# Optimization experiments

Measured on AMD Instinct MI355X. Metric: run time of the kernel, lower is better.

## Reference

```python
"""Hybrid diffusion-backbone layer (post-norm DeepNorm, adaLN conditioning, parallel head groups).

Each layer splits its mixing width into two parallel head groups that read the same
adaLN-modulated normalised input through ONE combined input projection:
  * Fourier group (FNet style): real part of the 2-D DFT over (positions, group channels),
    4 channel groups of 64 channels each,
  * retention group (RetNet style): 6 heads, multi-scale exponential decay, chunkwise-recurrent
    form, bidirectional (forward scan + backward scan with separate learned decays, summed),
    axial 2-D rotary on latent q/k, per-head RMS group norm and swish output gate.
Group outputs are concatenated and mapped by ONE output projection. Channel mixer: dense SwiGLU.
Post-norm: x <- LayerNorm(alpha * x + gate * sublayer(modulate(LN(x)))).
Context tokens are an un-noised prefix through the same weights, modulated by c_ctx; they only
read context; latent retention scans start from the final context scan state of each direction.

Inputs:  x (BATCH, SEQ, D_MODEL), c (BATCH, D_MODEL), ctx (BATCH, CTX_LEN, D_MODEL), c_ctx (D_MODEL,),
         per-layer weights stacked on a leading DEPTH axis.
Output:  latent stream (BATCH, SEQ, D_MODEL).
"""
import jax, jax.numpy as jnp
from jax import lax

D_MODEL = 1024
BATCH = 16
SEQ = 2048
DEPTH = 1

GRID_W = 64
CTX_LEN = 256
FOURIER_WIDTH = D_MODEL // 4
FOURIER_GROUPS = 4
FOURIER_GROUP_DIM = FOURIER_WIDTH // FOURIER_GROUPS
RET_WIDTH = D_MODEL - FOURIER_WIDTH
RET_HEADS = 6
RET_V_DIM = RET_WIDTH // RET_HEADS
RET_QK_DIM = RET_V_DIM // 2
RET_QK_WIDTH = RET_HEADS * RET_QK_DIM
RET_CHUNK = 128
ROPE_BASE = 10000.0
D_FF = -(-8 * D_MODEL // (3 * 256)) * 256
PROJ_WIDTH = FOURIER_WIDTH + 2 * RET_QK_WIDTH + 2 * RET_WIDTH
LN_EPS = 1e-6
DEEPNORM_ALPHA = (2.0 * DEPTH) ** 0.25
DEEPNORM_BETA = (8.0 * DEPTH) ** -0.25


F32 = jnp.float32


def layer_norm(x, g=None, b=None):
    x32 = x.astype(F32)
    mu = jnp.mean(x32, axis=-1, keepdims=True)
    var = jnp.mean(jnp.square(x32 - mu), axis=-1, keepdims=True)
    y = (x32 - mu) * lax.rsqrt(var + LN_EPS)
    if g is not None:
        y = y * g.astype(F32) + b.astype(F32)
    return y.astype(x.dtype)


def modulate(xn, shift, scale):
    return xn * (1.0 + scale) + shift


def rope_1d(x, pos):
    nf = x.shape[-1] // 2
    freqs = ROPE_BASE ** (-jnp.arange(nf, dtype=F32) / nf)
    ang = pos[:, None] * freqs[None, :]
    cos = jnp.cos(ang)[None, :, None, :]
    sin = jnp.sin(ang)[None, :, None, :]
    x32 = x.astype(F32)
    x1, x2 = x32[..., :nf], x32[..., nf:]
    return jnp.concatenate([x1 * cos - x2 * sin, x1 * sin + x2 * cos], axis=-1).astype(x.dtype)


def axial_rope(x, row_pos, col_pos):
    half = x.shape[-1] // 2
    return jnp.concatenate([rope_1d(x[..., :half], row_pos), rope_1d(x[..., half:], col_pos)], axis=-1)


def chunk_retention(q, k, v, log_gamma, state0, strict):
    """Chunkwise-recurrent retention in scan order.
    q, k: (B, N, H, dk); v: (B, N, H, dv); log_gamma: (H,) f32; state0: (B, H, dk, dv) f32.
    strict=True drops the diagonal (token reading itself) so two directions do not double count.
    Returns outputs (B, N, H, dv) f32 and final state (B, H, dk, dv) f32."""
    B, N, H, dk = q.shape
    dv = v.shape[-1]
    nC = N // RET_CHUNK
    idx = jnp.arange(RET_CHUNK, dtype=F32)
    diff = idx[:, None] - idx[None, :]
    mask = (diff > 0) if strict else (diff >= 0)
    safe = jnp.where(mask, diff, 0.0)
    decay_inner = jnp.where(mask[None], jnp.exp(log_gamma[:, None, None] * safe[None]), 0.0)
    xi = jnp.exp(log_gamma[:, None] * (idx[None, :] + 1.0))
    zeta = jnp.exp(log_gamma[:, None] * (RET_CHUNK - 1.0 - idx[None, :]))
    g_chunk = jnp.exp(log_gamma * RET_CHUNK)

    def to_chunks(t, d):
        return t.astype(F32).reshape(B, nC, RET_CHUNK, H, d).transpose(1, 0, 3, 2, 4)

    qc, kc, vc = to_chunks(q, dk), to_chunks(k, dk), to_chunks(v, dv)

    def step(state, inp):
        qi, ki, vi = inp
        scores = jnp.einsum('bhcd,bhld->bhcl', qi, ki) * decay_inner[None]
        inner = jnp.einsum('bhcl,bhle->bhce', scores, vi)
        cross = jnp.einsum('bhcd,bhde->bhce', qi, state) * xi[None, :, :, None]
        new_state = g_chunk[None, :, None, None] * state + jnp.einsum(
            'bhld,bhle->bhde', ki * zeta[None, :, :, None], vi)
        return new_state, inner + cross

    final, out = lax.scan(step, state0, (qc, kc, vc))
    out = out.transpose(1, 0, 3, 2, 4).reshape(B, N, H, dv)
    return out, final


def bidirectional_retention(q, k, v, lg_f, lg_b, state_f, state_b):
    rev = lambda t: jnp.flip(t, axis=1)
    y_f, fin_f = chunk_retention(q, k, v, lg_f, state_f, False)
    y_b, fin_b = chunk_retention(rev(q), rev(k), rev(v), lg_b, state_b, True)
    return y_f + rev(y_b), fin_f, fin_b


def mixer_inputs(u, w_in):
    p = u @ w_in
    f, q, k, v, g = jnp.split(p, [FOURIER_WIDTH, FOURIER_WIDTH + RET_QK_WIDTH,
                                  FOURIER_WIDTH + 2 * RET_QK_WIDTH,
                                  FOURIER_WIDTH + 2 * RET_QK_WIDTH + RET_WIDTH], axis=-1)
    B, N = u.shape[0], u.shape[1]
    q = q.reshape(B, N, RET_HEADS, RET_QK_DIM)
    k = k.reshape(B, N, RET_HEADS, RET_QK_DIM) * (RET_QK_DIM ** -0.5)
    v = v.reshape(B, N, RET_HEADS, RET_V_DIM)
    return f, q, k, v, g


def fourier_mix(f):
    B, N, _ = f.shape
    fg = f.reshape(B, N, FOURIER_GROUPS, FOURIER_GROUP_DIM).astype(F32)
    out = jnp.fft.fft2(fg, axes=(1, 3), norm="ortho").real
    return out.reshape(B, N, FOURIER_WIDTH).astype(f.dtype)


def gated_group_norm(y, g):
    B, N = y.shape[0], y.shape[1]
    y = y * lax.rsqrt(jnp.mean(jnp.square(y), axis=-1, keepdims=True) + LN_EPS)
    return (y.reshape(B, N, RET_WIDTH) * jax.nn.silu(g.astype(F32))).astype(g.dtype)


def swiglu(u, wg, wu, wd):
    return (jax.nn.silu(u @ wg) * (u @ wu)) @ wd


def setup_inputs(seed: int = 0) -> dict:
    key = jax.random.key(seed)
    ks = jax.random.split(key, 16)
    nrm = lambda k, shape, s: jax.random.normal(k, shape, F32) * s
    h = jnp.arange(RET_HEADS, dtype=F32)
    p = 2.0 ** (-5.0 - h)
    decay_logit = jnp.log((1.0 - p) / p)
    return {
        "x": nrm(ks[0], (BATCH, SEQ, D_MODEL), 1.0),
        "c": nrm(ks[1], (BATCH, D_MODEL), 1.0),
        "ctx": nrm(ks[2], (BATCH, CTX_LEN, D_MODEL), 1.0),
        "c_ctx": nrm(ks[3], (D_MODEL,), 1.0),
        "w_mod": nrm(ks[4], (DEPTH, D_MODEL, 6 * D_MODEL), 0.5 * D_MODEL ** -0.5),
        "b_mod": nrm(ks[5], (DEPTH, 6 * D_MODEL), 0.01),
        "w_in": nrm(ks[6], (DEPTH, D_MODEL, PROJ_WIDTH), D_MODEL ** -0.5),
        "w_out": nrm(ks[7], (DEPTH, D_MODEL, D_MODEL), DEEPNORM_BETA * D_MODEL ** -0.5),
        "decay_fwd": decay_logit[None, :] + nrm(ks[8], (DEPTH, RET_HEADS), 0.1),
        "decay_bwd": decay_logit[None, :] + nrm(ks[9], (DEPTH, RET_HEADS), 0.1),
        "ln1_g": 1.0 + nrm(ks[10], (DEPTH, D_MODEL), 0.02),
        "ln1_b": nrm(ks[11], (DEPTH, D_MODEL), 0.02),
        "w_ffn_gate": nrm(ks[12], (DEPTH, D_MODEL, D_FF), D_MODEL ** -0.5),
        "w_ffn_up": nrm(ks[13], (DEPTH, D_MODEL, D_FF), D_MODEL ** -0.5),
        "w_ffn_down": nrm(ks[14], (DEPTH, D_FF, D_MODEL), DEEPNORM_BETA * D_FF ** -0.5),
        "ln2_g": 1.0 + nrm(ks[15], (DEPTH, D_MODEL), 0.02),
        "ln2_b": nrm(jax.random.fold_in(ks[15], 1), (DEPTH, D_MODEL), 0.02),
    }


def reference(x, c, ctx, c_ctx, w_mod, b_mod, w_in, w_out, decay_fwd, decay_bwd,
              ln1_g, ln1_b, w_ffn_gate, w_ffn_up, w_ffn_down, ln2_g, ln2_b):
    B, N, _ = x.shape
    rows = N // GRID_W
    row_pos = jnp.repeat(jnp.arange(rows), GRID_W).astype(F32)
    col_pos = jnp.tile(jnp.arange(GRID_W), rows).astype(F32)
    state0 = jnp.zeros((B, RET_HEADS, RET_QK_DIM, RET_V_DIM), F32)

    for l in range(DEPTH):
        last = l == DEPTH - 1
        mod_x = jax.nn.silu(c) @ w_mod[l] + b_mod[l]
        mod_c = jax.nn.silu(c_ctx) @ w_mod[l] + b_mod[l]
        sh1, sc1, gt1, sh2, sc2, gt2 = jnp.split(mod_x[:, None, :], 6, axis=-1)
        csh1, csc1, cgt1, csh2, csc2, cgt2 = jnp.split(mod_c[None, None, :], 6, axis=-1)
        lg_f = jax.nn.log_sigmoid(decay_fwd[l].astype(F32))
        lg_b = jax.nn.log_sigmoid(decay_bwd[l].astype(F32))

        uc = modulate(layer_norm(ctx), csh1, csc1)
        fc, qc, kc, vc, gc = mixer_inputs(uc, w_in[l])
        yc, st_f, st_b = bidirectional_retention(qc, kc, vc, lg_f, lg_b, state0, state0)

        u = modulate(layer_norm(x), sh1, sc1)
        f, q, k, v, g = mixer_inputs(u, w_in[l])
        q = axial_rope(q, row_pos, col_pos)
        k = axial_rope(k, row_pos, col_pos)
        y, _, _ = bidirectional_retention(q, k, v, lg_f, lg_b, st_f, st_b)
        mix = jnp.concatenate([fourier_mix(f), gated_group_norm(y, g)], axis=-1) @ w_out[l]
        x = layer_norm(DEEPNORM_ALPHA * x + gt1 * mix, ln1_g[l], ln1_b[l])
        u2 = modulate(layer_norm(x), sh2, sc2)
        x = layer_norm(DEEPNORM_ALPHA * x + gt2 * swiglu(u2, w_ffn_gate[l], w_ffn_up[l], w_ffn_down[l]),
                       ln2_g[l], ln2_b[l])

        if not last:
            mix_c = jnp.concatenate([fourier_mix(fc), gated_group_norm(yc, gc)], axis=-1) @ w_out[l]
            ctx = layer_norm(DEEPNORM_ALPHA * ctx + cgt1 * mix_c, ln1_g[l], ln1_b[l])
            uc2 = modulate(layer_norm(ctx), csh2, csc2)
            ctx = layer_norm(DEEPNORM_ALPHA * ctx + cgt2 * swiglu(uc2, w_ffn_gate[l], w_ffn_up[l], w_ffn_down[l]),
                             ln2_g[l], ln2_b[l])

    return x
```

## Files before the change

kernel.hip:

```cpp
#include <hip/hip_runtime.h>
#include <hip/hip_cooperative_groups.h>
#include <cstdio>
#include <cstdint>
namespace cg = cooperative_groups;
namespace pg8 {
#define PG8_LAS __attribute__((address_space(3)))
typedef unsigned short bf16_t;
typedef short bf16x8 __attribute__((ext_vector_type(8)));
typedef float f32x4 __attribute__((ext_vector_type(4)));
typedef unsigned u32x4 __attribute__((ext_vector_type(4)));
constexpr int BM = 256, BK = 64, HALF = 128, HTB = HALF * BK * 2  , STAGE_BYTES = 8 * HTB, NXCD = 8, WGM = 8;

__host__ __device__ __forceinline__ int lds_byte(int r, int c) { const int st = (r >> 4) * 2 + (c >> 5), rr = r & 15, cc = c & 31, ob = rr * 64 + cc * 2; return st * 1024 + (ob ^ (((ob >> 9) & 1) << 5)); }
__host__ __device__ __forceinline__ void stage_rc(int b, int& R, int& C) { const int st = b / 1024, sb = b % 1024, swz = sb ^ (((sb >> 9) & 1) << 5); R = (st >> 1) * 16 + swz / 64; C = (st & 1) * 32 + (swz % 64) / 2; }
__host__ __device__ __forceinline__ int perm32(int rho) { const int n = rho >> 4, i = rho & 15; return 8 * (i >> 2) + 4 * n + (i & 3); }

struct Unit { int pm, pn; };
struct Gemm { const bf16_t* A; const bf16_t* Bt; int M, N, K; };

struct StaticOrder {
    int nM, nN, nwg, G, c;
    __host__ __device__ void init(int M, int N, int G_, int c_) { nM = M / BM; nN = N / BM; nwg = nM * nN; G = G_; c = c_; }
    __host__ __device__ bool next(int i, Unit& u) const {
        const long L = (long)i * G + c; if (L >= nwg) return false;
        int wgid = (int)L; { const int q = nwg / NXCD, r = nwg % NXCD, xcd = wgid % NXCD, off = wgid / NXCD; wgid = (xcd < r ? xcd * (q + 1) : r * (q + 1) + (xcd - r) * q) + off; }
        const int nig = WGM * nN, gid = wgid / nig, fm = gid * WGM, gsz = (nM - fm) < WGM ? (nM - fm) : WGM;
        u.pm = fm + ((wgid % nig) % gsz); u.pn = (wgid % nig) / gsz; return true;
    }
    __device__ __forceinline__ void a_ready(const Unit&) const {}
    __device__ __forceinline__ void done(const Unit&) const {}
};
__device__ __forceinline__ unsigned cvt_pk_bf16(float lo, float hi) { unsigned r; asm volatile("v_cvt_pk_bf16_f32 %0, %1, %2" : "=v"(r) : "v"(lo), "v"(hi)); return r; }
typedef float f32x2 __attribute__((ext_vector_type(2)));
template <class Epi, class Sched, bool ALIGN_EPI = false, bool SP2 = false>
__device__ __forceinline__ void gemm_phase(PG8_LAS unsigned char* lds, const Gemm g, const Sched& S, const Epi& E) {
    const int tid = threadIdx.x, wid = __builtin_amdgcn_readfirstlane(tid >> 6), lane = tid & 63, wr = wid >> 2, wc = wid & 3, fr = lane & 15, fq = lane >> 4;
    const int K = g.K, nt = K / BK;
    unsigned voffA[2], voffB[2];
#pragma unroll
    for (int i = 0; i < 2; ++i) { int R, C; stage_rc(tid * 16 + i * 8192, R, C); const int Rb = Epi::PERM ? ((R & ~31) + perm32(R & 31)) : R;
        voffA[i] = (unsigned)(R * K + C) * 2u; voffB[i] = (unsigned)(Rb * K + C) * 2u; }
    const size_t kstep = (size_t)(BK * 2);
    const size_t hstep = (size_t)HALF * K * 2;
    const size_t tstep = 2 * hstep;
    const unsigned ldsw = (unsigned)wid * 1024u;
    const int aoff = lds_byte(wr * 64 + fr, fq * 8), boff = lds_byte(wc * 32 + fr, fq * 8);
#define PG8_SA(b, h) (((b) * 2 + (h)) * HTB)
#define PG8_SB(b, h) ((4 + (b) * 2 + (h)) * HTB)
#define PG8_STAGE(bufoff, gbase, voff) do { _Pragma("unroll") for (int _i = 0; _i < 2; ++_i) \
        __builtin_amdgcn_global_load_lds((const unsigned*)((const char*)(gbase) + (voff)[_i]), (PG8_LAS unsigned*)(lds + (bufoff) + ldsw + _i * 8192), 16, 0, 0); } while (0)
#define PG8_LDA(dst, b, h) do { _Pragma("unroll") for (int m = 0; m < 4; ++m) _Pragma("unroll") for (int k = 0; k < 2; ++k) dst[m][k] = *(const PG8_LAS bf16x8*)(lds + PG8_SA(b, h) + aoff + m * 2048 + k * 1024); } while (0)
#define PG8_LDB(dst, b, h) do { _Pragma("unroll") for (int n = 0; n < 2; ++n) _Pragma("unroll") for (int k = 0; k < 2; ++k) dst[n][k] = *(const PG8_LAS bf16x8*)(lds + PG8_SB(b, h) + boff + n * 2048 + k * 1024); } while (0)
#define PG8_MMA(ai, bj, At, Bt) do { __builtin_amdgcn_s_setprio(1); _Pragma("unroll") for (int m = 0; m < 4; ++m) _Pragma("unroll") for (int n = 0; n < 2; ++n) _Pragma("unroll") for (int k = 0; k < 2; ++k) \
        acc[ai][bj][m][n] = __builtin_amdgcn_mfma_f32_16x16x32_bf16(Bt[n][k], At[m][k], acc[ai][bj][m][n], 0, 0, 0); __builtin_amdgcn_s_setprio(0); } while (0)
#define PG8_WAIT_V(n) asm volatile("s_waitcnt vmcnt(" #n ")" ::: "memory")
#define PG8_WAIT_L(n) asm volatile("s_waitcnt lgkmcnt(" #n ")" ::: "memory")
#define PG8_BAR __builtin_amdgcn_s_barrier()
#define PG8_SCHED __builtin_amdgcn_sched_barrier(0)
    Unit cur, nxt; int ui = 0;
    if (!S.next(0, cur)) return;
    f32x4 acc[2][2][4][2];
#pragma unroll
    for (int a = 0; a < 2; ++a)
#pragma unroll
        for (int b = 0; b < 2; ++b)
#pragma unroll
            for (int m = 0; m < 4; ++m)
#pragma unroll
                for (int n = 0; n < 2; ++n) acc[a][b][m][n] = (f32x4){0.f, 0.f, 0.f, 0.f};
    bf16x8 At[4][2], B0[2][2], B1[2][2];
    const char* cA = (const char*)g.A + (size_t)cur.pm * tstep; const char* cB = (const char*)g.Bt + (size_t)cur.pn * tstep;
    S.a_ready(cur);
    if constexpr (SP2) {
        PG8_STAGE(PG8_SB(0, 0), cB, voffB); PG8_STAGE(PG8_SB(0, 1), cB + hstep, voffB); PG8_STAGE(PG8_SA(0, 0), cA, voffA); PG8_STAGE(PG8_SA(0, 1), cA + hstep, voffA);
        if (wr == 1) PG8_BAR;
        PG8_WAIT_V(2); PG8_BAR;
        PG8_STAGE(PG8_SB(1, 0), cB + kstep, voffB); PG8_STAGE(PG8_SA(1, 0), cA + kstep, voffA); PG8_STAGE(PG8_SB(1, 1), cB + hstep + kstep, voffB);
        PG8_WAIT_V(6); PG8_BAR;
    } else {
        PG8_STAGE(PG8_SB(0, 0), cB, voffB); PG8_STAGE(PG8_SA(0, 0), cA, voffA); PG8_STAGE(PG8_SB(0, 1), cB + hstep, voffB); PG8_STAGE(PG8_SA(0, 1), cA + hstep, voffA);
        if (wr == 1) PG8_BAR;
        PG8_WAIT_V(4); PG8_BAR;
        PG8_STAGE(PG8_SB(1, 0), cB + kstep, voffB); PG8_STAGE(PG8_SA(1, 0), cA + kstep, voffA); PG8_STAGE(PG8_SB(1, 1), cB + hstep + kstep, voffB);
        PG8_WAIT_V(6); PG8_BAR;
    }
    for (;;) {
        const bool has_next = S.next(ui + 1, nxt);
        const char* nA = has_next ? (const char*)g.A + (size_t)nxt.pm * tstep : cA; const char* nB = has_next ? (const char*)g.Bt + (size_t)nxt.pn * tstep : cB;
        for (int t = 0; t < nt; t += 2) {
            const bool last = (t == nt - 2);
            const char* a1 = cA + (size_t)(t + 1) * kstep;
            const char* a2 = last ? nA : cA + (size_t)(t + 2) * kstep; const char* b2 = last ? nB : cB + (size_t)(t + 2) * kstep;
            const char* a3 = a2 + kstep; const char* b3 = b2 + kstep;
            if (last && has_next) S.a_ready(nxt);
            if constexpr (SP2) {
            PG8_LDB(B0, 0, 0); PG8_LDB(B1, 0, 1); PG8_SCHED; PG8_LDA(At, 0, 0); PG8_STAGE(PG8_SA(1, 1), a1 + hstep, voffA);
            PG8_WAIT_V(8); PG8_WAIT_L(0); PG8_BAR; PG8_MMA(0, 0, At, B0); PG8_MMA(0, 1, At, B1); PG8_BAR; PG8_SCHED;
            PG8_LDA(At, 0, 1); PG8_STAGE(PG8_SB(0, 0), b2, voffB); PG8_STAGE(PG8_SB(0, 1), b2 + hstep, voffB); PG8_STAGE(PG8_SA(0, 0), a2, voffA);
            PG8_WAIT_V(8); PG8_WAIT_L(0); PG8_BAR; PG8_MMA(1, 0, At, B0); PG8_MMA(1, 1, At, B1); PG8_BAR; PG8_SCHED;
            PG8_LDB(B0, 1, 0); PG8_LDB(B1, 1, 1); PG8_SCHED; PG8_LDA(At, 1, 0); PG8_STAGE(PG8_SA(0, 1), a2 + hstep, voffA);
            PG8_WAIT_V(8); PG8_WAIT_L(0); PG8_BAR; PG8_MMA(0, 0, At, B0); PG8_MMA(0, 1, At, B1); PG8_BAR; PG8_SCHED;
            PG8_LDA(At, 1, 1); PG8_STAGE(PG8_SB(1, 0), b3, voffB); PG8_STAGE(PG8_SB(1, 1), b3 + hstep, voffB); PG8_STAGE(PG8_SA(1, 0), a3, voffA);
            PG8_WAIT_V(8); PG8_WAIT_L(0); PG8_BAR; PG8_MMA(1, 0, At, B0); PG8_MMA(1, 1, At, B1); PG8_BAR; PG8_SCHED;
            } else {
            PG8_LDB(B0, 0, 0); PG8_SCHED; PG8_LDA(At, 0, 0); PG8_STAGE(PG8_SA(1, 1), a1 + hstep, voffA);
            PG8_WAIT_L(8); PG8_BAR; PG8_WAIT_L(0); PG8_MMA(0, 0, At, B0); PG8_BAR; PG8_SCHED;
            PG8_LDB(B1, 0, 1); PG8_STAGE(PG8_SB(0, 0), b2, voffB);
            PG8_BAR; PG8_WAIT_L(0); PG8_MMA(0, 1, At, B1); PG8_BAR;
            PG8_LDA(At, 0, 1); PG8_STAGE(PG8_SA(0, 0), a2, voffA);
            PG8_BAR; PG8_WAIT_L(0); PG8_MMA(1, 0, At, B0); PG8_BAR; PG8_SCHED;
            PG8_STAGE(PG8_SB(0, 1), b2 + hstep, voffB);
            PG8_WAIT_V(6); PG8_BAR; PG8_MMA(1, 1, At, B1); PG8_BAR;
            PG8_LDB(B0, 1, 0); PG8_SCHED; PG8_LDA(At, 1, 0); PG8_STAGE(PG8_SA(0, 1), a2 + hstep, voffA);
            PG8_WAIT_L(8); PG8_BAR; PG8_WAIT_L(0); PG8_MMA(0, 0, At, B0); PG8_BAR; PG8_SCHED;
            PG8_LDB(B1, 1, 1); PG8_STAGE(PG8_SB(1, 0), b3, voffB);
            PG8_BAR; PG8_WAIT_L(0); PG8_MMA(0, 1, At, B1); PG8_BAR;
            PG8_LDA(At, 1, 1); PG8_STAGE(PG8_SA(1, 0), a3, voffA);
            PG8_BAR; PG8_WAIT_L(0); PG8_MMA(1, 0, At, B0); PG8_BAR; PG8_SCHED;
            PG8_STAGE(PG8_SB(1, 1), b3 + hstep, voffB);
            PG8_WAIT_V(6); PG8_BAR; PG8_MMA(1, 1, At, B1); PG8_BAR;
            }
        }
        if constexpr (ALIGN_EPI) { if (wr == 0) PG8_BAR; }
        if constexpr (!Epi::AFTER_DRAIN) { E(acc, cur, wr, wc, fr, fq); S.done(cur); }
        if (!has_next) break;
#pragma unroll
        for (int a = 0; a < 2; ++a)
#pragma unroll
            for (int b = 0; b < 2; ++b)
#pragma unroll
                for (int m = 0; m < 4; ++m)
#pragma unroll
                    for (int n = 0; n < 2; ++n) acc[a][b][m][n] = (f32x4){0.f, 0.f, 0.f, 0.f};
        cur = nxt; cA = nA; cB = nB; ++ui;
        if constexpr (ALIGN_EPI) { if (wr == 1) PG8_BAR; }
    }
    PG8_WAIT_V(0);
    if constexpr (!ALIGN_EPI) { if (wr == 0) PG8_BAR; }
    PG8_BAR;
    if constexpr (Epi::AFTER_DRAIN) { E.fused(acc, cur, wr, wc, fr, fq, lds, wid, lane); S.done(cur); }
#undef PG8_SA
#undef PG8_SB
#undef PG8_STAGE
#undef PG8_LDA
#undef PG8_LDB
#undef PG8_MMA
#undef PG8_WAIT_V
#undef PG8_WAIT_L
#undef PG8_BAR
#undef PG8_SCHED
}
}

#define LAS __attribute__((address_space(3)))
typedef unsigned short bf16_t;
typedef short bf16x8 __attribute__((ext_vector_type(8)));
typedef float f32x4 __attribute__((ext_vector_type(4)));
typedef unsigned u32x4 __attribute__((ext_vector_type(4)));
typedef unsigned u32x2 __attribute__((ext_vector_type(2)));

constexpr int T_LAT = 32768, T_ALL = 36864, DM = 1024, NP = 2816, DFF = 2816, NMOD = 6144, MIXW = 1280;
constexpr float ALPHA = 1.189207115002721f, LN_EPS = 1e-6f;
constexpr int LDS_BYTES = 147456;
constexpr int NTHREADS = 512;
constexpr size_t OFF_MOD = 4096;
constexpr size_t OFF_ROPE = OFF_MOD + (size_t)17 * NMOD * 4;
constexpr size_t OFF_BTIN = OFF_ROPE + 8192;
constexpr size_t OFF_BTOUT = OFF_BTIN + (size_t)NP * DM * 2;
constexpr size_t OFF_BTGU = OFF_BTOUT + (size_t)DM * MIXW * 2;
constexpr size_t OFF_BTD = OFF_BTGU + (size_t)2 * DFF * DM * 2;
constexpr size_t OFF_DFT = OFF_BTD + (size_t)DM * DFF * 2;
constexpr size_t OFF_U = OFF_DFT + (size_t)4096 * 2048 * 2;
constexpr size_t OFF_P = OFF_U + (size_t)T_ALL * DM * 2;
constexpr size_t OFF_ST = OFF_P + (size_t)T_ALL * NP * 2;
constexpr size_t OFF_SBF = OFF_ST + (size_t)1728 * 2 * 8192 * 4;
constexpr size_t WS_END = OFF_SBF + (size_t)1536 * 2 * 8192 * 2;

struct Params { const float* in[17]; float* out; unsigned char* ws; };
enum { I_X = 0, I_C, I_CTX, I_CCTX, I_WMOD, I_BMOD, I_WIN, I_WOUT, I_DF, I_DB, I_L1G, I_L1B, I_WG, I_WU, I_WD, I_L2G, I_L2B };

__device__ __forceinline__ float bf2f(unsigned v) { return __uint_as_float(v << 16); }
__device__ __forceinline__ unsigned pk2(float lo, float hi) { return pg8::cvt_pk_bf16(lo, hi); }
__device__ __forceinline__ float silu_f(float x) { return x * __builtin_amdgcn_rcpf(1.f + __expf(-x)); }
__device__ __forceinline__ float wave_sum(float v) {
#pragma unroll
    for (int o = 1; o < 64; o <<= 1) v += __shfl_xor(v, o);
    return v;
}
__device__ __forceinline__ float logsig(float x) { return fminf(x, 0.f) - log1pf(expf(-fabsf(x))); }
__device__ __forceinline__ bf16x8 lds_frag(const LAS bf16_t* p) { return *(const LAS bf16x8*)p; }
#define MFMA16(X, Y, ACC) __builtin_amdgcn_mfma_f32_16x16x32_bf16((X), (Y), (ACC), 0, 0, 0)

__device__ __forceinline__ void conv_tile(const float* W, int ldw, int ks0, int c0, int permtype, float scale, bf16_t* dst, int ldd, int j0, int kk0, LAS float* S, int tid) {
#pragma unroll
    for (int i = 0; i < 8; ++i) { const int idx = tid + 512 * i, r = idx >> 6, c = idx & 63; S[r * 65 + c] = W[(size_t)(ks0 + r) * ldw + c0 + c]; }
    __syncthreads();
    const int s = tid >> 3, ch = tid & 7; const int cs = (s & 32) + (permtype ? pg8::perm32(s & 31) : (s & 31));
    float v[8];
#pragma unroll
    for (int i = 0; i < 8; ++i) v[i] = S[(8 * ch + i) * 65 + cs] * scale;
    u32x4 o; o.x = pk2(v[0], v[1]); o.y = pk2(v[2], v[3]); o.z = pk2(v[4], v[5]); o.w = pk2(v[6], v[7]);
    *(u32x4*)(dst + (size_t)(j0 + s) * ldd + kk0 + 8 * ch) = o;
    __syncthreads();
}
__device__ __forceinline__ void fold_tile(const float* Win, int g, int kc, bf16_t* BtIn, LAS float* S, int tid) {
    LAS float* ct = S + 64 * 65; LAS float* st = ct + 64;
#pragma unroll
    for (int i = 0; i < 8; ++i) { const int idx = tid + 512 * i, r = idx >> 6, c = idx & 63; S[r * 65 + c] = Win[(size_t)(64 * kc + r) * 2560 + 64 * g + c]; }
    if (tid < 64) { float sv, cv; sincospif((float)tid * (1.f / 32.f), &sv, &cv); ct[tid] = cv; st[tid] = sv; }
    __syncthreads();
    const int s = tid >> 3, ch = tid & 7; const int cp = (s & 32) + pg8::perm32(s & 31);
    float ac[8], as[8];
#pragma unroll
    for (int i = 0; i < 8; ++i) { ac[i] = 0.f; as[i] = 0.f; }
    for (int c = 0; c < 64; ++c) { const int m = (c * cp) & 63; const float cv = ct[m], sv = st[m];
#pragma unroll
        for (int i = 0; i < 8; ++i) { const float a = S[(8 * ch + i) * 65 + c]; ac[i] += a * cv; as[i] += a * sv; } }
    u32x4 o; o.x = pk2(ac[0] * .125f, ac[1] * .125f); o.y = pk2(ac[2] * .125f, ac[3] * .125f); o.z = pk2(ac[4] * .125f, ac[5] * .125f); o.w = pk2(ac[6] * .125f, ac[7] * .125f);
    *(u32x4*)(BtIn + (size_t)(64 * g + s) * DM + 64 * kc + 8 * ch) = o;
    o.x = pk2(as[0] * .125f, as[1] * .125f); o.y = pk2(as[2] * .125f, as[3] * .125f); o.z = pk2(as[4] * .125f, as[5] * .125f); o.w = pk2(as[6] * .125f, as[7] * .125f);
    *(u32x4*)(BtIn + (size_t)(256 + 64 * g + s) * DM + 64 * kc + 8 * ch) = o;
    __syncthreads();
}
__device__ __forceinline__ void phase0a(const Params& p, LAS unsigned char* lds, int blk, int G, int tid) {
    unsigned char* ws = p.ws;
    LAS float* S = (LAS float*)lds;
    bf16_t* BtIn = (bf16_t*)(ws + OFF_BTIN); bf16_t* BtOut = (bf16_t*)(ws + OFF_BTOUT); bf16_t* BtGU = (bf16_t*)(ws + OFF_BTGU); bf16_t* BtD = (bf16_t*)(ws + OFF_BTD);
    if (blk < 192) {
        LAS float* sl = S; LAS float* red = S + 17 * 1024;
        for (int i = tid; i < 17 * 1024; i += 512) { const int r = i >> 10, k = i & 1023; const float v = r < 16 ? p.in[I_C][r * 1024 + k] : p.in[I_CCTX][k]; sl[i] = v / (1.f + expf(-v)); }
        __syncthreads();
        for (int t = blk; t < 192; t += G) {
            const int c0 = 32 * t, c4 = tid & 7, ks = tid >> 3;
            f32x4 acc[17];
#pragma unroll
            for (int r = 0; r < 17; ++r) acc[r] = (f32x4){0.f, 0.f, 0.f, 0.f};
            for (int kk = 0; kk < 16; ++kk) { const int k = 16 * ks + kk; const f32x4 w = *(const f32x4*)(p.in[I_WMOD] + (size_t)k * NMOD + c0 + 4 * c4);
#pragma unroll
                for (int r = 0; r < 17; ++r) acc[r] += sl[r * 1024 + k] * w; }
#pragma unroll
            for (int r = 0; r < 17; ++r)
#pragma unroll
                for (int j = 0; j < 4; ++j) { float v = acc[r][j]; v += __shfl_xor(v, 8); v += __shfl_xor(v, 16); v += __shfl_xor(v, 32); acc[r][j] = v; }
            const int lane = tid & 63, w = tid >> 6;
            if (lane < 8) {
#pragma unroll
                for (int r = 0; r < 17; ++r)
#pragma unroll
                    for (int j = 0; j < 4; ++j) red[(w * 17 + r) * 32 + 4 * c4 + j] = acc[r][j]; }
            __syncthreads();
            for (int i = tid; i < 17 * 32; i += 512) { const int r = i >> 5, cc = i & 31; float v = p.in[I_BMOD][c0 + cc];
#pragma unroll
                for (int ww = 0; ww < 8; ++ww) v += red[(ww * 17 + r) * 32 + cc];
                ((float*)(ws + OFF_MOD))[r * NMOD + c0 + cc] = v; }
            __syncthreads();
        }
    }
    if (blk == G - 1) {
        for (int i = tid; i < 1024; i += 512) { const int pos = i >> 4, fi = i & 15; const float f = (float)pow(10000.0, -(double)fi / 16.0); const float ang = (float)pos * f;
            double sv, cv; sincospi((double)ang * 0.31830988618379067154, &sv, &cv); ((float*)(ws + OFF_ROPE))[2 * i] = (float)cv; ((float*)(ws + OFF_ROPE))[2 * i + 1] = (float)sv; }
    }
    __syncthreads();
    for (int it = blk; it < 3072; it += G) {
        int r = it;
        if (r < 64) { fold_tile(p.in[I_WIN], r >> 4, r & 15, BtIn, S, tid); continue; } r -= 64;
        if (r < 576) { const int jt = r >> 4, kt = r & 15, jj0 = 64 * jt; conv_tile(p.in[I_WIN], 2560, 64 * kt, 256 + jj0, jj0 < 768 ? 0 : 1, (jj0 >= 384 && jj0 < 768) ? 0.125f : 1.f, BtIn, DM, 512 + jj0, 64 * kt, S, tid); continue; } r -= 576;
        if (r < 320) { const int kt = r >> 4, jt = r & 15, kk0 = 64 * kt; conv_tile(p.in[I_WOUT], 1024, kk0 < 256 ? kk0 : kk0 - 256, 64 * jt, 0, 1.f, BtOut, MIXW, 64 * jt, kk0, S, tid); continue; } r -= 320;
        if (r < 1408) { const int jt = r >> 4, kt = r & 15, pn = jt >> 2, q = jt & 3; conv_tile(q < 2 ? p.in[I_WG] : p.in[I_WU], DFF, 64 * kt, 128 * pn + 64 * (q & 1), 1, 1.f, BtGU, DM, 64 * jt, 64 * kt, S, tid); continue; } r -= 1408;
        { const int kt = r >> 4, jt = r & 15; conv_tile(p.in[I_WD], 1024, 64 * kt, 64 * jt, 0, 1.f, BtD, DFF, 64 * jt, 64 * kt, S, tid); }
    }
    for (int i = tid; i < 2048; i += 512) S[i] = cospif((float)i * (1.f / 1024.f)) * 0.02209708691207961f;
    __syncthreads();
    bf16_t* dft = (bf16_t*)(ws + OFF_DFT);
    for (int t = blk; t < 2048; t += G) {
        const int row = 2 * t + (tid >> 8), n0 = 8 * (tid & 255); const int np = row & 2047, off = row >= 2048 ? 512 : 0;
        float v[8];
#pragma unroll
        for (int i = 0; i < 8; ++i) v[i] = S[(np * (n0 + i) + off) & 2047];
        u32x4 o; o.x = pk2(v[0], v[1]); o.y = pk2(v[2], v[3]); o.z = pk2(v[4], v[5]); o.w = pk2(v[6], v[7]);
        *(u32x4*)(dft + (size_t)row * 2048 + n0) = o;
    }
}

__device__ __forceinline__ void load16(const float* row, int lane, float (&v)[16]) {
    const f32x4 a = *(const f32x4*)(row + 8 * lane), b = *(const f32x4*)(row + 8 * lane + 4), c = *(const f32x4*)(row + 512 + 8 * lane), d = *(const f32x4*)(row + 512 + 8 * lane + 4);
#pragma unroll
    for (int j = 0; j < 4; ++j) { v[j] = a[j]; v[4 + j] = b[j]; v[8 + j] = c[j]; v[12 + j] = d[j]; }
}
__device__ __forceinline__ void store16(float* row, int lane, const float (&v)[16]) {
    *(f32x4*)(row + 8 * lane) = (f32x4){v[0], v[1], v[2], v[3]}; *(f32x4*)(row + 8 * lane + 4) = (f32x4){v[4], v[5], v[6], v[7]};
    *(f32x4*)(row + 512 + 8 * lane) = (f32x4){v[8], v[9], v[10], v[11]}; *(f32x4*)(row + 512 + 8 * lane + 4) = (f32x4){v[12], v[13], v[14], v[15]};
}
__device__ __forceinline__ void store16_bf(bf16_t* row, int lane, const float (&v)[16]) {
    u32x4 o; o.x = pk2(v[0], v[1]); o.y = pk2(v[2], v[3]); o.z = pk2(v[4], v[5]); o.w = pk2(v[6], v[7]); *(u32x4*)(row + 8 * lane) = o;
    o.x = pk2(v[8], v[9]); o.y = pk2(v[10], v[11]); o.z = pk2(v[12], v[13]); o.w = pk2(v[14], v[15]); *(u32x4*)(row + 512 + 8 * lane) = o;
}
__device__ __forceinline__ void ln_norm(float (&v)[16]) {
    float s = 0.f;
#pragma unroll
    for (int i = 0; i < 16; ++i) s += v[i];
    const float mean = wave_sum(s) * (1.f / 1024.f); float s2 = 0.f;
#pragma unroll
    for (int i = 0; i < 16; ++i) { v[i] -= mean; s2 += v[i] * v[i]; }
    const float rstd = 1.f / sqrtf(wave_sum(s2) * (1.f / 1024.f) + LN_EPS);
#pragma unroll
    for (int i = 0; i < 16; ++i) v[i] *= rstd;
}
__device__ __forceinline__ void modulate16(float (&v)[16], const float* sh, const float* sc, int lane) {
    float a[16], b[16]; load16(sh, lane, a); load16(sc, lane, b);
#pragma unroll
    for (int i = 0; i < 16; ++i) v[i] = v[i] * (1.f + b[i]) + a[i];
}
__device__ __forceinline__ void affine16(float (&v)[16], const float* g, const float* be, int lane) {
    float a[16], b[16]; load16(g, lane, a); load16(be, lane, b);
#pragma unroll
    for (int i = 0; i < 16; ++i) v[i] = v[i] * a[i] + b[i];
}
__device__ __forceinline__ void phase0b(const Params& p, int blk, int G, int tid) {
    const int lane = tid & 63, gw = blk * 8 + (tid >> 6); const float* mod = (const float*)(p.ws + OFF_MOD); bf16_t* U = (bf16_t*)(p.ws + OFF_U);
    for (int row = gw; row < T_ALL; row += G * 8) {
        const float* src = row < T_LAT ? p.in[I_X] + (size_t)row * DM : p.in[I_CTX] + (size_t)(row - T_LAT) * DM; const int mr = row < T_LAT ? (row >> 11) : 16;
        float v[16]; load16(src, lane, v); ln_norm(v); modulate16(v, mod + mr * NMOD, mod + mr * NMOD + 1024, lane); store16_bf(U + (size_t)row * DM, lane, v);
    }
}
__device__ __forceinline__ void phase6(const Params& p, int blk, int G, int tid) {
    const int lane = tid & 63, gw = blk * 8 + (tid >> 6); const float* mod = (const float*)(p.ws + OFF_MOD); bf16_t* U2 = (bf16_t*)(p.ws + OFF_U); const float* Y1 = (const float*)(p.ws + OFF_P);
    for (int row = gw; row < T_LAT; row += G * 8) {
        float v[16]; load16(Y1 + (size_t)row * DM, lane, v); ln_norm(v); affine16(v, p.in[I_L1G], p.in[I_L1B], lane); store16(p.out + (size_t)row * DM, lane, v);
        ln_norm(v); const int mr = row >> 11; modulate16(v, mod + mr * NMOD + 3072, mod + mr * NMOD + 4096, lane); store16_bf(U2 + (size_t)row * DM, lane, v);
    }
// ... 72 lines not shown
                for (int bj = 0; bj < 2; ++bj)
#pragma unroll
                    for (int n = 0; n < 2; ++n) { const f32x4 xv = *(const f32x4*)(X + ro + bj * 128 + n * 16); *(f32x4*)(Y + ro + bj * 128 + n * 16) = ALPHA * xv + gv[bj][n] * acc[ai][bj][m][n]; } }
    }
};
struct EpiUp {
    static constexpr bool PERM = false, AFTER_DRAIN = false;
    bf16_t* H;
    __device__ __forceinline__ void operator()(const f32x4 (&acc)[2][2][4][2], const pg8::Unit& u, int wr, int wc, int fr, int fq) const {
        const int row0 = u.pm * 256 + wr * 64 + fr, col0 = u.pn * 128 + wc * 32 + 8 * fq;
#pragma unroll
        for (int ai = 0; ai < 2; ++ai)
#pragma unroll
            for (int m = 0; m < 4; ++m) { float h[8];
#pragma unroll
                for (int n = 0; n < 2; ++n)
#pragma unroll
                    for (int j = 0; j < 4; ++j) h[4 * n + j] = silu_f(acc[ai][0][m][n][j]) * acc[ai][1][m][n][j];
                u32x4 o; o.x = pk2(h[0], h[1]); o.y = pk2(h[2], h[3]); o.z = pk2(h[4], h[5]); o.w = pk2(h[6], h[7]);
                *(u32x4*)(H + (size_t)(row0 + ai * 128 + m * 16) * DFF + col0) = o; }
    }
};
struct EpiF {
    static constexpr bool PERM = false, AFTER_DRAIN = false;
    bf16_t* MIX;
    __device__ __forceinline__ void operator()(const f32x4 (&acc)[2][2][4][2], const pg8::Unit& u, int wr, int wc, int fr, int fq) const {
        const int part = u.pm >> 3, pmm = u.pm & 7, b = u.pn >> 1; const int row0 = b * 2048 + pmm * 256 + wr * 64 + fr, col0 = part * 256 + wc * 32 + 4 * fq;
#pragma unroll
        for (int ai = 0; ai < 2; ++ai)
#pragma unroll
            for (int m = 0; m < 4; ++m) { bf16_t* rp = MIX + (size_t)(row0 + ai * 128 + m * 16) * MIXW + col0;
#pragma unroll
                for (int bj = 0; bj < 2; ++bj)
#pragma unroll
                    for (int n = 0; n < 2; ++n) { const f32x4 v = acc[ai][bj][m][n]; u32x2 o; o.x = pk2(v[0], v[1]); o.y = pk2(v[2], v[3]); *(u32x2*)(rp + bj * 128 + n * 16) = o; } }
    }
};

__device__ __forceinline__ void ft_item(const bf16_t* P, bf16_t* FT, int item, LAS bf16_t* T, int tid) {
    const int ti = item >> 3, ci = item & 7, r0 = 64 * ti, b = r0 >> 11, n0 = r0 & 2047, ch0 = 64 * ci;
    { const int tok = tid >> 3, oct = tid & 7; const u32x4 v = *(const u32x4*)(P + (size_t)(r0 + tok) * NP + ch0 + 8 * oct);
#pragma unroll
      for (int j = 0; j < 4; ++j) { T[(8 * oct + 2 * j) * 66 + tok] = (bf16_t)(v[j] & 0xffffu); T[(8 * oct + 2 * j + 1) * 66 + tok] = (bf16_t)(v[j] >> 16); } }
    __syncthreads();
    { const int ch = tid >> 3, to = tid & 7; const LAS unsigned* s = (const LAS unsigned*)(T + ch * 66 + 8 * to); u32x4 o; o.x = s[0]; o.y = s[1]; o.z = s[2]; o.w = s[3];
      *(u32x4*)(FT + (size_t)(b * 512 + ch0 + ch) * 2048 + n0 + 8 * to) = o; }
    __syncthreads();
}
__device__ __forceinline__ void load_vt(const bf16_t* Pv, LAS bf16_t* Vt, int tid) {
#pragma unroll
    for (int i = 0; i < 4; ++i) { const int idx = tid + 512 * i, l = idx >> 4, oct = idx & 15; const u32x4 v = *(const u32x4*)(Pv + (size_t)l * NP + 8 * oct);
#pragma unroll
        for (int j = 0; j < 4; ++j) { Vt[(8 * oct + 2 * j) * 136 + l] = (bf16_t)(v[j] & 0xffffu); Vt[(8 * oct + 2 * j + 1) * 136 + l] = (bf16_t)(v[j] >> 16); } }
}
__device__ __forceinline__ void state_unit(const Params& p, int u, LAS bf16_t* sm, int tid) {
    const bf16_t* P = (const bf16_t*)(p.ws + OFF_P); float* ST = (float*)(p.ws + OFF_ST);
    int h, R0;
    if (u < 1536) { const int b = u / 96, c = u & 15; h = (u >> 4) % 6; R0 = b * 2048 + 128 * c; }
    else { const int uu = u - 1536, b = uu / 12, c = uu & 1; h = (uu >> 1) % 6; R0 = T_LAT + b * 256 + 128 * c; }
    const float lgf = logsig(p.in[I_DF][h]), lgb = logsig(p.in[I_DB][h]);
    LAS bf16_t* Vt = sm; LAS bf16_t* Kf = Vt + 128 * 136; LAS bf16_t* Kb = Kf + 64 * 136;
    load_vt(P + (size_t)R0 * NP + 1280 + 128 * h, Vt, tid);
#pragma unroll
    for (int i = 0; i < 2; ++i) { const int idx = tid + 512 * i, l = idx >> 3, oct = idx & 7; const u32x4 v = *(const u32x4*)(P + (size_t)(R0 + l) * NP + 896 + 64 * h + 8 * oct);
        const float zf = __expf(lgf * (float)(127 - l)), zb = __expf(lgb * (float)l);
#pragma unroll
        for (int j = 0; j < 4; ++j) { const float k0 = bf2f(v[j] & 0xffffu), k1 = bf2f(v[j] >> 16); const unsigned f2 = pk2(k0 * zf, k1 * zf), b2 = pk2(k0 * zb, k1 * zb);
            Kf[(8 * oct + 2 * j) * 136 + l] = (bf16_t)(f2 & 0xffffu); Kf[(8 * oct + 2 * j + 1) * 136 + l] = (bf16_t)(f2 >> 16);
            Kb[(8 * oct + 2 * j) * 136 + l] = (bf16_t)(b2 & 0xffffu); Kb[(8 * oct + 2 * j + 1) * 136 + l] = (bf16_t)(b2 >> 16); } }
    __syncthreads();
    const int w = tid >> 6, lane = tid & 63, fr = lane & 15, q = lane >> 4;
#pragma unroll
    for (int dir = 0; dir < 2; ++dir) { const LAS bf16_t* Kz = dir ? Kb : Kf; f32x4 acc[4];
#pragma unroll
        for (int dt = 0; dt < 4; ++dt) acc[dt] = (f32x4){0.f, 0.f, 0.f, 0.f};
#pragma unroll
        for (int ks = 0; ks < 4; ++ks) { const bf16x8 y = lds_frag(Vt + (16 * w + fr) * 136 + 32 * ks + 8 * q);
#pragma unroll
            for (int dt = 0; dt < 4; ++dt) acc[dt] = MFMA16(lds_frag(Kz + (16 * dt + fr) * 136 + 32 * ks + 8 * q), y, acc[dt]); }
        float* o = ST + ((size_t)(u * 2 + dir) * 128 + 16 * w + fr) * 64 + 4 * q;
#pragma unroll
        for (int dt = 0; dt < 4; ++dt) *(f32x4*)(o + 16 * dt) = acc[dt]; }
    __syncthreads();
}
__device__ __forceinline__ void phase2(const Params& p, LAS unsigned char* lds, int blk, int G, int tid) {
    const bf16_t* P = (const bf16_t*)(p.ws + OFF_P); bf16_t* FT = (bf16_t*)(p.ws + OFF_U);
    for (int it = blk; it < 4096; it += G) ft_item(P, FT, it, (LAS bf16_t*)lds, tid);
    for (int u = blk; u < 1728; u += G) state_unit(p, u, (LAS bf16_t*)lds, tid);
}
__device__ __forceinline__ void phase3(const Params& p, int blk, int G, int tid) {
    const float* ST = (const float*)(p.ws + OFF_ST); bf16_t* SBF = (bf16_t*)(p.ws + OFF_SBF);
    for (int it = blk * NTHREADS + tid; it < 96 * 2 * 2048; it += G * NTHREADS) {
        const int e4 = it & 2047, dir = (it >> 11) & 1, bh = it >> 12, h = bh % 6;
        const float lg = logsig(dir ? p.in[I_DB][h] : p.in[I_DF][h]), g128 = expf(lg * 128.f);
        const f32x4 c0 = *(const f32x4*)(ST + ((size_t)(1536 + bh * 2) * 2 + dir) * 8192 + 4 * e4), c1 = *(const f32x4*)(ST + ((size_t)(1536 + bh * 2 + 1) * 2 + dir) * 8192 + 4 * e4);
        f32x4 s = dir ? (c0 + g128 * c1) : (g128 * c0 + c1);
        for (int i = 0; i < 16; ++i) { const int c = dir ? 15 - i : i; const size_t o = ((size_t)(bh * 16 + c) * 2 + dir) * 8192 + 4 * e4;
            u32x2 w; w.x = pk2(s[0], s[1]); w.y = pk2(s[2], s[3]); *(u32x2*)(SBF + o) = w;
            s = g128 * s + *(const f32x4*)(ST + o); }
    }
}
__device__ __forceinline__ void ret_unit(const Params& p, int u, LAS bf16_t* sm, int tid) {
    const bf16_t* P = (const bf16_t*)(p.ws + OFF_P); const bf16_t* SBF = (const bf16_t*)(p.ws + OFF_SBF); bf16_t* MIX = (bf16_t*)(p.ws + OFF_ST);
    const int b = u / 96, c = u & 15, h = (u >> 4) % 6, R0 = b * 2048 + 128 * c;
    const float lgf = logsig(p.in[I_DF][h]), lgb = logsig(p.in[I_DB][h]);
    LAS bf16_t* Qs = sm; LAS bf16_t* Ks = Qs + 128 * 72; LAS bf16_t* Ps = Ks + 128 * 72; LAS bf16_t* Vt = Ps + 128 * 136; LAS bf16_t* Sf = Vt + 128 * 136; LAS bf16_t* Sb = Sf + 128 * 72;
#pragma unroll
    for (int i = 0; i < 2; ++i) { const int idx = tid + 512 * i, l = idx >> 3, oct = idx & 7; const bf16_t* src = P + (size_t)(R0 + l) * NP + 64 * h + 8 * oct;
        *(LAS u32x4*)(Qs + l * 72 + 8 * oct) = *(const u32x4*)(src + 512); *(LAS u32x4*)(Ks + l * 72 + 8 * oct) = *(const u32x4*)(src + 896);
        *(LAS u32x4*)(Sf + l * 72 + 8 * oct) = *(const u32x4*)(SBF + (size_t)(u * 2) * 8192 + idx * 8); *(LAS u32x4*)(Sb + l * 72 + 8 * oct) = *(const u32x4*)(SBF + (size_t)(u * 2 + 1) * 8192 + idx * 8); }
    load_vt(P + (size_t)R0 * NP + 1280 + 128 * h, Vt, tid);
    __syncthreads();
    const int w = tid >> 6, lane = tid & 63, fr = lane & 15, q = lane >> 4, ci = 16 * w + fr;
    bf16x8 yq[2]; yq[0] = lds_frag(Qs + ci * 72 + 8 * q); yq[1] = lds_frag(Qs + ci * 72 + 32 + 8 * q);
#pragma unroll
    for (int lt = 0; lt < 8; ++lt) { f32x4 a = (f32x4){0.f, 0.f, 0.f, 0.f};
        a = MFMA16(lds_frag(Ks + (16 * lt + fr) * 72 + 8 * q), yq[0], a); a = MFMA16(lds_frag(Ks + (16 * lt + fr) * 72 + 32 + 8 * q), yq[1], a);
        float pv[4];
#pragma unroll
        for (int j = 0; j < 4; ++j) { const int d = ci - (16 * lt + 4 * q + j); pv[j] = a[j] * __expf(d >= 0 ? lgf * (float)d : -lgb * (float)d); }
        u32x2 o; o.x = pk2(pv[0], pv[1]); o.y = pk2(pv[2], pv[3]); *(LAS u32x2*)(Ps + ci * 136 + 16 * lt + 4 * q) = o; }
    __syncthreads();
    f32x4 ai[8], af[8], ab[8];
#pragma unroll
    for (int et = 0; et < 8; ++et) { ai[et] = (f32x4){0.f, 0.f, 0.f, 0.f}; af[et] = ai[et]; ab[et] = ai[et]; }
#pragma unroll
    for (int ks = 0; ks < 4; ++ks) { const bf16x8 y = lds_frag(Ps + ci * 136 + 32 * ks + 8 * q);
#pragma unroll
        for (int et = 0; et < 8; ++et) ai[et] = MFMA16(lds_frag(Vt + (16 * et + fr) * 136 + 32 * ks + 8 * q), y, ai[et]); }
#pragma unroll
    for (int ks = 0; ks < 2; ++ks) {
#pragma unroll
        for (int et = 0; et < 8; ++et) { af[et] = MFMA16(lds_frag(Sf + (16 * et + fr) * 72 + 32 * ks + 8 * q), yq[ks], af[et]); ab[et] = MFMA16(lds_frag(Sb + (16 * et + fr) * 72 + 32 * ks + 8 * q), yq[ks], ab[et]); } }
    const float xf = __expf(lgf * (float)(ci + 1)), xb = __expf(lgb * (float)(128 - ci)); float ss = 0.f;
#pragma unroll
    for (int et = 0; et < 8; ++et) { ai[et] = ai[et] + xf * af[et] + xb * ab[et]; ss += ai[et][0] * ai[et][0] + ai[et][1] * ai[et][1] + ai[et][2] * ai[et][2] + ai[et][3] * ai[et][3]; }
    ss += __shfl_xor(ss, 16); ss += __shfl_xor(ss, 32);
    const float rn = 1.f / sqrtf(ss * (1.f / 128.f) + LN_EPS);
    const bf16_t* gp = P + (size_t)(R0 + ci) * NP + 2048 + 128 * h + 4 * q; bf16_t* op = MIX + (size_t)(R0 + ci) * MIXW + 512 + 128 * h + 4 * q;
#pragma unroll
    for (int et = 0; et < 8; ++et) { const u32x2 gv = *(const u32x2*)(gp + 16 * et);
        const float g0 = bf2f(gv.x & 0xffffu), g1 = bf2f(gv.x >> 16), g2 = bf2f(gv.y & 0xffffu), g3 = bf2f(gv.y >> 16);
        u32x2 o; o.x = pk2(ai[et][0] * rn * silu_f(g0), ai[et][1] * rn * silu_f(g1)); o.y = pk2(ai[et][2] * rn * silu_f(g2), ai[et][3] * rn * silu_f(g3));
        *(u32x2*)(op + 16 * et) = o; }
    __syncthreads();
}

__global__ __launch_bounds__(512, 2) void fwd_megakernel(Params p) {
    extern __shared__ __attribute__((aligned(16))) unsigned char shm[];
    LAS unsigned char* lds = (LAS unsigned char*)shm;
    cg::grid_group grid = cg::this_grid();
    const int tid = threadIdx.x, blk = blockIdx.x, G = gridDim.x;
    unsigned char* ws = p.ws;
    phase0a(p, lds, blk, G, tid);
    grid.sync();
    phase0b(p, blk, G, tid);
    grid.sync();
    {
        pg8::Gemm g{(const bf16_t*)(ws + OFF_U), (const bf16_t*)(ws + OFF_BTIN), T_ALL, NP, DM};
        SchedIn S; S.so.init(T_LAT, NP, G, blk); S.G = G; S.c = blk;
        EpiIn E{(bf16_t*)(ws + OFF_P), (const float*)(ws + OFF_ROPE)};
        pg8::gemm_phase<EpiIn, SchedIn, true, true>(lds, g, S, E);
    }
    grid.sync();
    phase2(p, lds, blk, G, tid);
    grid.sync();
    phase3(p, blk, G, tid);
    grid.sync();
    {
        pg8::Gemm g{(const bf16_t*)(ws + OFF_DFT), (const bf16_t*)(ws + OFF_U), 4096, 8192, 2048};
        SchedF S{G, blk}; EpiF E{(bf16_t*)(ws + OFF_ST)};
        pg8::gemm_phase<EpiF, SchedF, true, true>(lds, g, S, E);
        __syncthreads();
        for (int u = blk; u < 1536; u += G) ret_unit(p, u, (LAS bf16_t*)lds, tid);
    }
    grid.sync();
    {
        pg8::Gemm g{(const bf16_t*)(ws + OFF_ST), (const bf16_t*)(ws + OFF_BTOUT), T_LAT, DM, MIXW};
        pg8::StaticOrder S; S.init(T_LAT, DM, G, blk);
        EpiRes E{(float*)(ws + OFF_P), p.in[I_X], (const float*)(ws + OFF_MOD) + 2048};
        pg8::gemm_phase<EpiRes, pg8::StaticOrder, true, true>(lds, g, S, E);
    }
    grid.sync();
    phase6(p, blk, G, tid);
    grid.sync();
    {
        pg8::Gemm g{(const bf16_t*)(ws + OFF_U), (const bf16_t*)(ws + OFF_BTGU), T_LAT, 2 * DFF, DM};
        pg8::StaticOrder S; S.init(T_LAT, 2 * DFF, G, blk);
        EpiUp E{(bf16_t*)(ws + OFF_P)};
        pg8::gemm_phase<EpiUp, pg8::StaticOrder, true, true>(lds, g, S, E);
    }
    grid.sync();
    {
        pg8::Gemm g{(const bf16_t*)(ws + OFF_P), (const bf16_t*)(ws + OFF_BTD), T_LAT, DM, DFF};
        pg8::StaticOrder S; S.init(T_LAT, DM, G, blk);
        EpiRes E{p.out, p.out, (const float*)(ws + OFF_MOD) + 5120};
        pg8::gemm_phase<EpiRes, pg8::StaticOrder, true, true>(lds, g, S, E);
    }
    grid.sync();
    phase9(p, blk, G, tid);
}

extern "C" void kernel_launch(void* const* d_in, const int* in_sizes, int n_in, void* d_out, int out_size, void* d_ws, size_t ws_size, hipStream_t stream) {
    static int grid = 0;
    if (grid == 0) {
        if (n_in != 17 || out_size != T_LAT * DM || ws_size < WS_END) { fprintf(stderr, "kernel_launch: unexpected shapes (n_in %d, out %d, ws %zu < %zu)\n", n_in, out_size, ws_size, (size_t)WS_END); grid = -1; return; }
        int dev = 0, cus = 0, per_cu = 0;
        hipGetDevice(&dev); hipDeviceGetAttribute(&cus, hipDeviceAttributeMultiprocessorCount, dev);
        if (hipFuncSetAttribute((const void*)fwd_megakernel, hipFuncAttributeMaxDynamicSharedMemorySize, LDS_BYTES) != hipSuccess) { fprintf(stderr, "kernel_launch: hipFuncSetAttribute failed\n"); grid = -1; return; }
        if (hipOccupancyMaxActiveBlocksPerMultiprocessor(&per_cu, (const void*)fwd_megakernel, NTHREADS, LDS_BYTES) != hipSuccess || per_cu < 1) { fprintf(stderr, "kernel_launch: occupancy query failed (%d)\n", per_cu); grid = -1; return; }
        grid = cus * per_cu;
    }
    if (grid < 0) return;
    Params p{};
    for (int i = 0; i < 17; ++i) p.in[i] = (const float*)d_in[i];
    p.out = (float*)d_out; p.ws = (unsigned char*)d_ws;
    void* args[] = {&p};
    hipError_t e = hipLaunchCooperativeKernel((const void*)fwd_megakernel, dim3(grid), dim3(NTHREADS), args, LDS_BYTES, stream);
    if (e != hipSuccess) fprintf(stderr, "kernel_launch: cooperative launch failed: %s (grid %d)\n", hipGetErrorString(e), grid);
}
```

Baseline: 1.600 ms.

## Replace cooperative grid syncs with hierarchical per-XCD atomic barrier

Swaps most cg grid.sync calls for a custom two-level barrier. Workgroups first arrive on a per-XCD counter, and one leader per XCD then arrives on a top-level counter, with generation words and s_sleep spinning. This is meant to cut cross-die atomic traffic and barrier latency between the many phases of the megakernel. The cost is a hand-written memory-ordering protocol with timeout escape hatches, which risks subtle races or silently broken synchronisation. The workspace offset is also shifted to make room for the barrier words.

```diff
diff --git a/kernel.hip b/kernel.hip
--- a/kernel.hip
+++ b/kernel.hip
@@ -163,7 +163,7 @@
 constexpr float ALPHA = 1.189207115002721f, LN_EPS = 1e-6f;
 constexpr int LDS_BYTES = 147456;
 constexpr int NTHREADS = 512;
-constexpr size_t OFF_MOD = 4096;
+constexpr size_t OFF_MOD = 16384;
 constexpr size_t OFF_ROPE = OFF_MOD + (size_t)17 * NMOD * 4;
 constexpr size_t OFF_BTIN = OFF_ROPE + 8192;
 constexpr size_t OFF_BTOUT = OFF_BTIN + (size_t)NP * DM * 2;
@@ -176,6 +176,75 @@
 constexpr size_t OFF_SBF = OFF_ST + (size_t)1728 * 2 * 8192 * 4;
 constexpr size_t WS_END = OFF_SBF + (size_t)1536 * 2 * 8192 * 2;
 
+#define XB_TMO      128
+#define XB_XCNT(j)  (256  + 64 * (j))
+#define XB_XSUB(j)  (1280 + 64 * (j))
+#define XB_XGEN(j)  (2304 + 64 * (j))
+#define XB_TOP      3328
+#define XB_TOPGEN   3392
+#define XCD_BAR_WORDS 3456
+#define XB_SPIN_CAP (1u << 18)
+
+__device__ __forceinline__ unsigned xb_ld(unsigned* p)              { return __hip_atomic_load(p, __ATOMIC_RELAXED, __HIP_MEMORY_SCOPE_AGENT); }
+__device__ __forceinline__ unsigned xb_add(unsigned* p, unsigned v) { return __hip_atomic_fetch_add(p, v, __ATOMIC_RELAXED, __HIP_MEMORY_SCOPE_AGENT); }
+__device__ __forceinline__ unsigned xb_xcc_id() { return (unsigned)__builtin_amdgcn_s_getreg((3 << 11) | 20) & 0xFu; }
+#define XB_SPIN(cond, bar) do { unsigned _sp = 0; while (cond) { __builtin_amdgcn_s_sleep(1); \
+    if ((++_sp & 255u) == 0u) { if (xb_ld(&(bar)[XB_TMO])) break; if (_sp > XB_SPIN_CAP) { atomicAdd(&(bar)[XB_TMO], 1u); break; } } } } while (0)
+
+struct XcdBarrier {
+    unsigned* bar; unsigned x;
+    volatile LAS unsigned* st;
+};
+
+__device__ __forceinline__ XcdBarrier xcd_barrier_post(unsigned* bar, volatile LAS unsigned* st) {
+    XcdBarrier b; b.bar = bar; b.x = xb_xcc_id(); b.st = st;
+    if (threadIdx.x == 0) (void)xb_add(&bar[XB_XCNT(b.x)], 1u);
+    return b;
+}
+__device__ __forceinline__ void xcd_barrier_complete(unsigned* bar, unsigned x, unsigned& nloc, unsigned& nx) {
+    const unsigned G = gridDim.x * gridDim.y * gridDim.z;
+    unsigned sum, cnt, mine, sp = 0u;
+    for (;;) {
+        sum = 0u; cnt = 0u; mine = 0u;
+#pragma unroll
+        for (unsigned j = 0; j < 16; ++j) { const unsigned c = xb_ld(&bar[XB_XCNT(j)]); sum += c; cnt += (c > 0u) ? 1u : 0u; mine = (j == x) ? c : mine; }
+        if (sum == G) break;
+        __builtin_amdgcn_s_sleep(1);
+        if ((++sp & 255u) == 0u) { if (xb_ld(&bar[XB_TMO])) break; if (sp > XB_SPIN_CAP) { atomicAdd(&bar[XB_TMO], 1u); break; } }
+    }
+    nloc = mine > 0u ? mine : 1u; nx = cnt > 0u ? cnt : 1u;
+}
+
+__device__ __forceinline__ void xcd_barrier(const XcdBarrier& b) {
+    asm volatile("s_waitcnt vmcnt(0)" ::: "memory");
+    __syncthreads();
+    if (threadIdx.x == 0) {
+        unsigned* bar = b.bar;
+        __builtin_amdgcn_s_waitcnt(0);
+        unsigned nloc = b.st[0], nx = b.st[1];
+        if (nloc == 0u) { xcd_barrier_complete(bar, b.x, nloc, nx); b.st[0] = nloc; b.st[1] = nx; }
+        const unsigned old = xb_add(&bar[XB_XSUB(b.x)], 1u);
+        const unsigned gen = old / nloc;
+        if (old + 1u == (gen + 1u) * nloc) {
+            __builtin_amdgcn_fence(__ATOMIC_RELEASE, "agent");
+            asm volatile("s_waitcnt vmcnt(0)" ::: "memory");
+            const unsigned og = xb_add(&bar[XB_TOP], 1u);
+            const unsigned tg = og / nx;
+            if (og + 1u == (tg + 1u) * nx) xb_add(&bar[XB_TOPGEN], 1u);
+            else XB_SPIN(xb_ld(&bar[XB_TOPGEN]) == tg, bar);
+            __builtin_amdgcn_fence(__ATOMIC_ACQUIRE, "agent");
+            xb_add(&bar[XB_XGEN(b.x)], 1u);
+            asm volatile("s_waitcnt vmcnt(0)" ::: "memory");
+        } else {
+            XB_SPIN(xb_ld(&bar[XB_XGEN(b.x)]) == gen, bar);
+            __builtin_amdgcn_fence(__ATOMIC_ACQUIRE, "agent");
+            asm volatile("s_waitcnt vmcnt(0)" ::: "memory");
+        }
+    }
+    __syncthreads();
+}
+
+
 struct Params { const float* in[17]; float* out; unsigned char* ws; };
 enum { I_X = 0, I_C, I_CTX, I_CCTX, I_WMOD, I_BMOD, I_WIN, I_WOUT, I_DF, I_DB, I_L1G, I_L1B, I_WG, I_WU, I_WD, I_L2G, I_L2B };
 
@@ -554,21 +623,26 @@
     cg::grid_group grid = cg::this_grid();
     const int tid = threadIdx.x, blk = blockIdx.x, G = gridDim.x;
     unsigned char* ws = p.ws;
+    volatile LAS unsigned* xst = (volatile LAS unsigned*)(lds + LDS_BYTES - 16);
+    if (tid < 4) xst[tid] = 0u;
+    if (blk == 0) for (int i = tid; i < XCD_BAR_WORDS; i += NTHREADS) ((unsigned*)ws)[i] = 0u;
+    __syncthreads();
     phase0a(p, lds, blk, G, tid);
     grid.sync();
+    const XcdBarrier xb = xcd_barrier_post((unsigned*)ws, xst);
     phase0b(p, blk, G, tid);
-    grid.sync();
+    xcd_barrier(xb);
     {
         pg8::Gemm g{(const bf16_t*)(ws + OFF_U), (const bf16_t*)(ws + OFF_BTIN), T_ALL, NP, DM};
         SchedIn S; S.so.init(T_LAT, NP, G, blk); S.G = G; S.c = blk;
         EpiIn E{(bf16_t*)(ws + OFF_P), (const float*)(ws + OFF_ROPE)};
         pg8::gemm_phase<EpiIn, SchedIn, true, true>(lds, g, S, E);
     }
-    grid.sync();
+    xcd_barrier(xb);
     phase2(p, lds, blk, G, tid);
-    grid.sync();
+    xcd_barrier(xb);
     phase3(p, blk, G, tid);
-    grid.sync();
+    xcd_barrier(xb);
     {
         pg8::Gemm g{(const bf16_t*)(ws + OFF_DFT), (const bf16_t*)(ws + OFF_U), 4096, 8192, 2048};
         SchedF S{G, blk}; EpiF E{(bf16_t*)(ws + OFF_ST)};
@@ -576,30 +650,30 @@
         __syncthreads();
         for (int u = blk; u < 1536; u += G) ret_unit(p, u, (LAS bf16_t*)lds, tid);
     }
-    grid.sync();
+    xcd_barrier(xb);
     {
         pg8::Gemm g{(const bf16_t*)(ws + OFF_ST), (const bf16_t*)(ws + OFF_BTOUT), T_LAT, DM, MIXW};
         pg8::StaticOrder S; S.init(T_LAT, DM, G, blk);
         EpiRes E{(float*)(ws + OFF_P), p.in[I_X], (const float*)(ws + OFF_MOD) + 2048};
         pg8::gemm_phase<EpiRes, pg8::StaticOrder, true, true>(lds, g, S, E);
     }
-    grid.sync();
+    xcd_barrier(xb);
     phase6(p, blk, G, tid);
-    grid.sync();
+    xcd_barrier(xb);
     {
         pg8::Gemm g{(const bf16_t*)(ws + OFF_U), (const bf16_t*)(ws + OFF_BTGU), T_LAT, 2 * DFF, DM};
         pg8::StaticOrder S; S.init(T_LAT, 2 * DFF, G, blk);
         EpiUp E{(bf16_t*)(ws + OFF_P)};
         pg8::gemm_phase<EpiUp, pg8::StaticOrder, true, true>(lds, g, S, E);
     }
-    grid.sync();
+    xcd_barrier(xb);
     {
         pg8::Gemm g{(const bf16_t*)(ws + OFF_P), (const bf16_t*)(ws + OFF_BTD), T_LAT, DM, DFF};
         pg8::StaticOrder S; S.init(T_LAT, DM, G, blk);
         EpiRes E{p.out, p.out, (const float*)(ws + OFF_MOD) + 5120};
         pg8::gemm_phase<EpiRes, pg8::StaticOrder, true, true>(lds, g, S, E);
     }
-    grid.sync();
+    xcd_barrier(xb);
     phase9(p, blk, G, tid);
 }
 
```

Measured after the change: 1.365 ms. 1.17x faster.
